# Kernel tuning notes

Measured on AMD Instinct MI355X. Metric: run time of the kernel, lower is better.

The kernel has to match this reference:

```python
"""Hybrid decoder block (DEPTH layers): parallel MLA + differential-attention branches, Griffin-style gated merge.

Inputs:
  x         (BATCH, SEQ, D_MODEL) float32   residual stream
  c         (BATCH, D_MODEL) float32        per-sequence conditioning vector
  positions (BATCH, SEQ) int32              token positions (rotary for MLA, ALiBi for diff-attn)
  per-layer weights stacked on a leading DEPTH axis.
Output:
  (BATCH, SEQ, D_MODEL) float32

Per layer:
  shift, scale, gate = c @ W_ada + b_ada
  h = RMSNorm_pre(x) * (1 + scale) + shift
  p = h @ W_in   (single combined projection; columns split among MLA q / kv-latent / rope-key,
                  diff-attn q / k / v, the two SiLU gate paths and the two merge gates)
  A = MLA(p) * silu(gate_A) @ W_oA ; B = DiffAttn(p) * silu(gate_B) @ W_oB
  y = (sigmoid(g_A) * A + sigmoid(g_B) * B) @ W_out
  x = x + gate * RMSNorm_post(y)
"""
import math
import jax, jax.numpy as jnp
from jax import lax

D_MODEL = 2048
BATCH = 2
SEQ = 4096
DEPTH = 1

MLA_HEADS = 8
MLA_NOPE = 128
MLA_ROPE = 64
MLA_V = 128
KV_RANK = 512
ROPE_THETA = 10000.0
MLA_WIDTH = MLA_HEADS * MLA_V

DIFF_HEADS = 8
DIFF_QK = 64
DIFF_V = 2 * DIFF_QK
DIFF_WIDTH = DIFF_HEADS * DIFF_V

Q_BLOCK = 128
EPS = 1e-6
NEG_INF = -1e30

SPLITS = (
    MLA_HEADS * (MLA_NOPE + MLA_ROPE),
    KV_RANK,
    MLA_ROPE,
    DIFF_HEADS * 2 * DIFF_QK,
    DIFF_HEADS * 2 * DIFF_QK,
    DIFF_WIDTH,
    MLA_WIDTH,
    DIFF_WIDTH,
    D_MODEL,
    D_MODEL,
)
IN_WIDTH = sum(SPLITS)


def rms_norm(x, g):
    xf = x.astype(jnp.float32)
    y = xf * lax.rsqrt(jnp.mean(xf * xf, axis=-1, keepdims=True) + EPS)
    return (y * g.astype(jnp.float32)).astype(x.dtype)


def rope(x, pos):
    half = x.shape[-1] // 2
    inv = ROPE_THETA ** (-jnp.arange(half, dtype=jnp.float32) / half)
    ang = pos.astype(jnp.float32)[..., None] * inv
    cos = jnp.cos(ang)[:, :, None, :]
    sin = jnp.sin(ang)[:, :, None, :]
    x1 = x[..., :half].astype(jnp.float32)
    x2 = x[..., half:].astype(jnp.float32)
    out = jnp.concatenate([x1 * cos - x2 * sin, x2 * cos + x1 * sin], axis=-1)
    return out.astype(x.dtype)


def mla_attention(q_nope, q_rope, k_nope, k_rope, v):
    B, S, H, dv = v.shape
    scale = (MLA_NOPE + MLA_ROPE) ** -0.5
    k_idx = jnp.arange(S)

    def block(i):
        start = i * Q_BLOCK
        qn = lax.dynamic_slice_in_dim(q_nope, start, Q_BLOCK, axis=1)
        qr = lax.dynamic_slice_in_dim(q_rope, start, Q_BLOCK, axis=1)
        s = (jnp.einsum('bqhd,bkhd->bhqk', qn, k_nope).astype(jnp.float32)
             + jnp.einsum('bqhd,bkd->bhqk', qr, k_rope).astype(jnp.float32)) * scale
        q_idx = start + jnp.arange(Q_BLOCK)
        causal = k_idx[None, :] <= q_idx[:, None]
        s = jnp.where(causal[None, None], s, NEG_INF)
        p = jax.nn.softmax(s, axis=-1)
        return jnp.einsum('bhqk,bkhd->bqhd', p.astype(v.dtype), v)

    out = lax.map(block, jnp.arange(S // Q_BLOCK))
    return out.transpose(1, 0, 2, 3, 4).reshape(B, S, H, dv)


def diff_attention(q, k, v, pos, lam):
    B, S, H, dv = v.shape
    scale = DIFF_QK ** -0.5
    slopes = 2.0 ** (-8.0 * jnp.arange(1, H + 1, dtype=jnp.float32) / H)
    posf = pos.astype(jnp.float32)
    k_idx = jnp.arange(S)

    def block(i):
        start = i * Q_BLOCK
        qb = lax.dynamic_slice_in_dim(q, start, Q_BLOCK, axis=1)
        pq = lax.dynamic_slice_in_dim(posf, start, Q_BLOCK, axis=1)
        s = jnp.einsum('bqhcd,bkhcd->bchqk', qb, k).astype(jnp.float32) * scale
        dist = jnp.abs(pq[:, :, None] - posf[:, None, :])
        s = s - slopes[None, None, :, None, None] * dist[:, None, None]
        q_idx = start + jnp.arange(Q_BLOCK)
        causal = k_idx[None, :] <= q_idx[:, None]
        s = jnp.where(causal[None, None, None], s, NEG_INF)
        p = jax.nn.softmax(s, axis=-1)
        a = p[:, 0] - lam * p[:, 1]
        return jnp.einsum('bhqk,bkhd->bqhd', a.astype(v.dtype), v)

    out = lax.map(block, jnp.arange(S // Q_BLOCK))
    return out.transpose(1, 0, 2, 3, 4).reshape(B, S, H, dv)


def setup_inputs(seed: int = 0) -> dict:
    key = jax.random.key(seed)
    ks = jax.random.split(key, 20)
    f32 = jnp.float32

    def w(k, shape, fan_in, mult=1.0):
        return jax.random.normal(k, shape, f32) * (mult * fan_in ** -0.5)

    def gain(k, shape):
        return 1.0 + 0.02 * jax.random.normal(k, shape, f32)

    x = jax.random.normal(ks[0], (BATCH, SEQ, D_MODEL), f32)
    c = jax.random.normal(ks[1], (BATCH, D_MODEL), f32)
    positions = jnp.broadcast_to(jnp.arange(SEQ, dtype=jnp.int32)[None, :], (BATCH, SEQ))
    return {
        "x": x,
        "c": c,
        "positions": positions,
        "w_ada": w(ks[2], (DEPTH, D_MODEL, 3 * D_MODEL), D_MODEL, 0.2),
        "b_ada": 0.01 * jax.random.normal(ks[3], (DEPTH, 3 * D_MODEL), f32),
        "g_pre": gain(ks[4], (DEPTH, D_MODEL)),
        "w_in": w(ks[5], (DEPTH, D_MODEL, IN_WIDTH), D_MODEL),
        "g_kv": gain(ks[6], (DEPTH, KV_RANK)),
        "w_ukv": w(ks[7], (DEPTH, KV_RANK, MLA_HEADS * (MLA_NOPE + MLA_V)), KV_RANK),
        "lambda_q1": 0.1 * jax.random.normal(ks[8], (DEPTH, DIFF_QK), f32),
        "lambda_k1": 0.1 * jax.random.normal(ks[9], (DEPTH, DIFF_QK), f32),
        "lambda_q2": 0.1 * jax.random.normal(ks[10], (DEPTH, DIFF_QK), f32),
        "lambda_k2": 0.1 * jax.random.normal(ks[11], (DEPTH, DIFF_QK), f32),
        "g_subln": gain(ks[12], (DEPTH, DIFF_V)),
        "w_o_mla": w(ks[13], (DEPTH, MLA_WIDTH, D_MODEL), MLA_WIDTH),
        "w_o_diff": w(ks[14], (DEPTH, DIFF_WIDTH, D_MODEL), DIFF_WIDTH),
        "w_out": w(ks[15], (DEPTH, D_MODEL, D_MODEL), D_MODEL),
        "g_post": gain(ks[16], (DEPTH, D_MODEL)),
    }


def reference(x, c, positions, w_ada, b_ada, g_pre, w_in, g_kv, w_ukv,
              lambda_q1, lambda_k1, lambda_q2, lambda_k2, g_subln,
              w_o_mla, w_o_diff, w_out, g_post):
    B, S, _ = x.shape
    split_points = []
    acc = 0
    for n in SPLITS[:-1]:
        acc += n
        split_points.append(acc)

    for l in range(DEPTH):
        lambda_init = 0.8 - 0.6 * math.exp(-0.3 * l)

        ada = c @ w_ada[l] + b_ada[l]
        shift, scale, gate = jnp.split(ada, 3, axis=-1)
        h = rms_norm(x, g_pre[l]) * (1.0 + scale[:, None]) + shift[:, None]

        proj = h @ w_in[l]
        (q_mla, c_kv, k_rope, q_diff, k_diff, v_diff,
         gate_mla, gate_diff, mg_mla, mg_diff) = jnp.split(proj, split_points, axis=-1)

        q_mla = q_mla.reshape(B, S, MLA_HEADS, MLA_NOPE + MLA_ROPE)
        q_nope = q_mla[..., :MLA_NOPE]
        q_rope = rope(q_mla[..., MLA_NOPE:], positions)
        kv = rms_norm(c_kv, g_kv[l]) @ w_ukv[l]
        kv = kv.reshape(B, S, MLA_HEADS, MLA_NOPE + MLA_V)
        k_nope = kv[..., :MLA_NOPE]
        v_mla = kv[..., MLA_NOPE:]
        k_rope = rope(k_rope[:, :, None, :], positions)[:, :, 0]
        o_mla = mla_attention(q_nope, q_rope, k_nope, k_rope, v_mla).reshape(B, S, MLA_WIDTH)
        y_mla = (o_mla * jax.nn.silu(gate_mla)) @ w_o_mla[l]

        lam = (jnp.exp(jnp.sum(lambda_q1[l].astype(jnp.float32) * lambda_k1[l].astype(jnp.float32)))
               - jnp.exp(jnp.sum(lambda_q2[l].astype(jnp.float32) * lambda_k2[l].astype(jnp.float32)))
               + lambda_init)
        qd = q_diff.reshape(B, S, DIFF_HEADS, 2, DIFF_QK)
        kd = k_diff.reshape(B, S, DIFF_HEADS, 2, DIFF_QK)
        vd = v_diff.reshape(B, S, DIFF_HEADS, DIFF_V)
        o_diff = diff_attention(qd, kd, vd, positions, lam)
        o_diff = (rms_norm(o_diff, g_subln[l]) * (1.0 - lambda_init)).reshape(B, S, DIFF_WIDTH)
        y_diff = (o_diff * jax.nn.silu(gate_diff)) @ w_o_diff[l]

        merged = jax.nn.sigmoid(mg_mla) * y_mla + jax.nn.sigmoid(mg_diff) * y_diff
        y = merged @ w_out[l]

        x = x + gate[:, None] * rms_norm(y, g_post[l])
    return x
```

## Files before the change

kernel.hip:

```cpp
#include <hip/hip_runtime.h>
#include <hip/hip_cooperative_groups.h>
#include <cstdio>
#include <cstdint>
namespace pg8 {
#define PG8_LAS __attribute__((address_space(3)))
typedef unsigned short bf16_t;
typedef short bf16x8 __attribute__((ext_vector_type(8)));
typedef float f32x4 __attribute__((ext_vector_type(4)));
typedef unsigned u32x4 __attribute__((ext_vector_type(4)));
constexpr int BM = 256, BK = 64, HALF = 128, HTB = HALF * BK * 2  , STAGE_BYTES = 8 * HTB, NXCD = 8, WGM = 8;

__host__ __device__ __forceinline__ int lds_byte(int r, int c) { const int st = (r >> 4) * 2 + (c >> 5), rr = r & 15, cc = c & 31, ob = rr * 64 + cc * 2; return st * 1024 + (ob ^ (((ob >> 9) & 1) << 5)); }
__host__ __device__ __forceinline__ void stage_rc(int b, int& R, int& C) { const int st = b / 1024, sb = b % 1024, swz = sb ^ (((sb >> 9) & 1) << 5); R = (st >> 1) * 16 + swz / 64; C = (st & 1) * 32 + (swz % 64) / 2; }
__host__ __device__ __forceinline__ int perm32(int rho) { const int n = rho >> 4, i = rho & 15; return 8 * (i >> 2) + 4 * n + (i & 3); }

struct Unit { int pm, pn; };
struct Gemm { const bf16_t* A; const bf16_t* Bt; int M, N, K; };

struct StaticOrder {
    int nM, nN, nwg, G, c;
    __host__ __device__ void init(int M, int N, int G_, int c_) { nM = M / BM; nN = N / BM; nwg = nM * nN; G = G_; c = c_; }
    __host__ __device__ bool next(int i, Unit& u) const {
        const long L = (long)i * G + c; if (L >= nwg) return false;
        int wgid = (int)L; { const int q = nwg / NXCD, r = nwg % NXCD, xcd = wgid % NXCD, off = wgid / NXCD; wgid = (xcd < r ? xcd * (q + 1) : r * (q + 1) + (xcd - r) * q) + off; }
        const int nig = WGM * nN, gid = wgid / nig, fm = gid * WGM, gsz = (nM - fm) < WGM ? (nM - fm) : WGM;
        u.pm = fm + ((wgid % nig) % gsz); u.pn = (wgid % nig) / gsz; return true;
    }
    __device__ __forceinline__ void a_ready(const Unit&) const {}
    __device__ __forceinline__ void done(const Unit&) const {}
};

__device__ __forceinline__ unsigned cvt_pk_bf16(float lo, float hi) { unsigned r; asm volatile("v_cvt_pk_bf16_f32 %0, %1, %2" : "=v"(r) : "v"(lo), "v"(hi)); return r; }
template <class Epi, class Sched, bool ALIGN_EPI = false, bool SP2 = false>
__device__ __forceinline__ void gemm_phase(PG8_LAS unsigned char* lds, const Gemm g, const Sched& S, const Epi& E) {
    int tid_ = threadIdx.x; asm volatile("" : "+v"(tid_));
    const int tid = tid_, wid = __builtin_amdgcn_readfirstlane(tid >> 6), lane = tid & 63, wr = wid >> 2, wc = wid & 3, fr = lane & 15, fq = lane >> 4;
    const int K = g.K, nt = K / BK;
    unsigned voffA[2], voffB[2];
#pragma unroll
    for (int i = 0; i < 2; ++i) { int R, C; stage_rc(tid * 16 + i * 8192, R, C); const int Rb = Epi::PERM ? ((R & ~31) + perm32(R & 31)) : R;
        voffA[i] = (unsigned)(R * K + C) * 2u; voffB[i] = (unsigned)(Rb * K + C) * 2u; }
    const size_t kstep = (size_t)(BK * 2);
    const size_t hstep = (size_t)HALF * K * 2;
    const size_t tstep = 2 * hstep;
    const unsigned ldsw = (unsigned)wid * 1024u;
    const int aoff = lds_byte(wr * 64 + fr, fq * 8), boff = lds_byte(wc * 32 + fr, fq * 8);
#define PG8_SA(b, h) (((b) * 2 + (h)) * HTB)
#define PG8_SB(b, h) ((4 + (b) * 2 + (h)) * HTB)
#define PG8_STAGE(bufoff, gbase, voff) do { _Pragma("unroll") for (int _i = 0; _i < 2; ++_i) \
        __builtin_amdgcn_global_load_lds((const unsigned*)((const char*)(gbase) + (voff)[_i]), (PG8_LAS unsigned*)(lds + (bufoff) + ldsw + _i * 8192), 16, 0, 0); } while (0)
#define PG8_LDA(dst, b, h) do { _Pragma("unroll") for (int m = 0; m < 4; ++m) _Pragma("unroll") for (int k = 0; k < 2; ++k) dst[m][k] = *(const PG8_LAS bf16x8*)(lds + PG8_SA(b, h) + aoff + m * 2048 + k * 1024); } while (0)
#define PG8_LDB(dst, b, h) do { _Pragma("unroll") for (int n = 0; n < 2; ++n) _Pragma("unroll") for (int k = 0; k < 2; ++k) dst[n][k] = *(const PG8_LAS bf16x8*)(lds + PG8_SB(b, h) + boff + n * 2048 + k * 1024); } while (0)
#define PG8_MMA(ai, bj, At, Bt) do { __builtin_amdgcn_s_setprio(1); _Pragma("unroll") for (int m = 0; m < 4; ++m) _Pragma("unroll") for (int n = 0; n < 2; ++n) _Pragma("unroll") for (int k = 0; k < 2; ++k) \
        acc[ai][bj][m][n] = __builtin_amdgcn_mfma_f32_16x16x32_bf16(Bt[n][k], At[m][k], acc[ai][bj][m][n], 0, 0, 0); __builtin_amdgcn_s_setprio(0); } while (0)
#define PG8_WAIT_V(n) asm volatile("s_waitcnt vmcnt(" #n ")" ::: "memory")
#define PG8_WAIT_L(n) asm volatile("s_waitcnt lgkmcnt(" #n ")" ::: "memory")
#define PG8_BAR __builtin_amdgcn_s_barrier()
#define PG8_SCHED __builtin_amdgcn_sched_barrier(0)
    Unit cur, nxt; int ui = 0;
    if (!S.next(0, cur)) return;
    f32x4 acc[2][2][4][2];
#pragma unroll
    for (int a = 0; a < 2; ++a)
#pragma unroll
        for (int b = 0; b < 2; ++b)
#pragma unroll
            for (int m = 0; m < 4; ++m)
#pragma unroll
                for (int n = 0; n < 2; ++n) acc[a][b][m][n] = (f32x4){0.f, 0.f, 0.f, 0.f};
    bf16x8 At[4][2], B0[2][2], B1[2][2];
    const char* cA = (const char*)g.A + (size_t)cur.pm * tstep; const char* cB = (const char*)g.Bt + (size_t)cur.pn * tstep;
    S.a_ready(cur);
    if constexpr (SP2) {
        PG8_STAGE(PG8_SB(0, 0), cB, voffB); PG8_STAGE(PG8_SB(0, 1), cB + hstep, voffB); PG8_STAGE(PG8_SA(0, 0), cA, voffA); PG8_STAGE(PG8_SA(0, 1), cA + hstep, voffA);
        if (wr == 1) PG8_BAR;
        PG8_WAIT_V(2); PG8_BAR;
        PG8_STAGE(PG8_SB(1, 0), cB + kstep, voffB); PG8_STAGE(PG8_SA(1, 0), cA + kstep, voffA); PG8_STAGE(PG8_SB(1, 1), cB + hstep + kstep, voffB);
        PG8_WAIT_V(6); PG8_BAR;
    } else {
        PG8_STAGE(PG8_SB(0, 0), cB, voffB); PG8_STAGE(PG8_SA(0, 0), cA, voffA); PG8_STAGE(PG8_SB(0, 1), cB + hstep, voffB); PG8_STAGE(PG8_SA(0, 1), cA + hstep, voffA);
        if (wr == 1) PG8_BAR;
        PG8_WAIT_V(4); PG8_BAR;
        PG8_STAGE(PG8_SB(1, 0), cB + kstep, voffB); PG8_STAGE(PG8_SA(1, 0), cA + kstep, voffA); PG8_STAGE(PG8_SB(1, 1), cB + hstep + kstep, voffB);
        PG8_WAIT_V(6); PG8_BAR;
    }
    for (;;) {
        const bool has_next = S.next(ui + 1, nxt);
        const char* nA = has_next ? (const char*)g.A + (size_t)nxt.pm * tstep : cA; const char* nB = has_next ? (const char*)g.Bt + (size_t)nxt.pn * tstep : cB;
        for (int t = 0; t < nt; t += 2) {
            const bool last = (t == nt - 2);
            const char* a1 = cA + (size_t)(t + 1) * kstep;
            const char* a2 = last ? nA : cA + (size_t)(t + 2) * kstep; const char* b2 = last ? nB : cB + (size_t)(t + 2) * kstep;
            const char* a3 = a2 + kstep; const char* b3 = b2 + kstep;
            if (last && has_next) S.a_ready(nxt);
            if constexpr (SP2) {
            PG8_LDB(B0, 0, 0); PG8_LDB(B1, 0, 1); PG8_SCHED; PG8_LDA(At, 0, 0); PG8_STAGE(PG8_SA(1, 1), a1 + hstep, voffA);
            PG8_WAIT_V(8); PG8_WAIT_L(0); PG8_BAR; PG8_MMA(0, 0, At, B0); PG8_MMA(0, 1, At, B1); PG8_BAR; PG8_SCHED;
            PG8_LDA(At, 0, 1); PG8_STAGE(PG8_SB(0, 0), b2, voffB); PG8_STAGE(PG8_SB(0, 1), b2 + hstep, voffB); PG8_STAGE(PG8_SA(0, 0), a2, voffA);
            PG8_WAIT_V(8); PG8_WAIT_L(0); PG8_BAR; PG8_MMA(1, 0, At, B0); PG8_MMA(1, 1, At, B1); PG8_BAR; PG8_SCHED;
            PG8_LDB(B0, 1, 0); PG8_LDB(B1, 1, 1); PG8_SCHED; PG8_LDA(At, 1, 0); PG8_STAGE(PG8_SA(0, 1), a2 + hstep, voffA);
            PG8_WAIT_V(8); PG8_WAIT_L(0); PG8_BAR; PG8_MMA(0, 0, At, B0); PG8_MMA(0, 1, At, B1); PG8_BAR; PG8_SCHED;
            PG8_LDA(At, 1, 1); PG8_STAGE(PG8_SB(1, 0), b3, voffB); PG8_STAGE(PG8_SB(1, 1), b3 + hstep, voffB); PG8_STAGE(PG8_SA(1, 0), a3, voffA);
            PG8_WAIT_V(8); PG8_WAIT_L(0); PG8_BAR; PG8_MMA(1, 0, At, B0); PG8_MMA(1, 1, At, B1); PG8_BAR; PG8_SCHED;
            } else {
            PG8_LDB(B0, 0, 0); PG8_SCHED; PG8_LDA(At, 0, 0); PG8_STAGE(PG8_SA(1, 1), a1 + hstep, voffA);
            PG8_WAIT_L(8); PG8_BAR; PG8_WAIT_L(0); PG8_MMA(0, 0, At, B0); PG8_BAR; PG8_SCHED;
            PG8_LDB(B1, 0, 1); PG8_STAGE(PG8_SB(0, 0), b2, voffB);
            PG8_BAR; PG8_WAIT_L(0); PG8_MMA(0, 1, At, B1); PG8_BAR;
            PG8_LDA(At, 0, 1); PG8_STAGE(PG8_SA(0, 0), a2, voffA);
            PG8_BAR; PG8_WAIT_L(0); PG8_MMA(1, 0, At, B0); PG8_BAR; PG8_SCHED;
            PG8_STAGE(PG8_SB(0, 1), b2 + hstep, voffB);
            PG8_WAIT_V(6); PG8_BAR; PG8_MMA(1, 1, At, B1); PG8_BAR;
            PG8_LDB(B0, 1, 0); PG8_SCHED; PG8_LDA(At, 1, 0); PG8_STAGE(PG8_SA(0, 1), a2 + hstep, voffA);
            PG8_WAIT_L(8); PG8_BAR; PG8_WAIT_L(0); PG8_MMA(0, 0, At, B0); PG8_BAR; PG8_SCHED;
            PG8_LDB(B1, 1, 1); PG8_STAGE(PG8_SB(1, 0), b3, voffB);
            PG8_BAR; PG8_WAIT_L(0); PG8_MMA(0, 1, At, B1); PG8_BAR;
            PG8_LDA(At, 1, 1); PG8_STAGE(PG8_SA(1, 0), a3, voffA);
            PG8_BAR; PG8_WAIT_L(0); PG8_MMA(1, 0, At, B0); PG8_BAR; PG8_SCHED;
            PG8_STAGE(PG8_SB(1, 1), b3 + hstep, voffB);
            PG8_WAIT_V(6); PG8_BAR; PG8_MMA(1, 1, At, B1); PG8_BAR;
            }
        }
        if constexpr (ALIGN_EPI) { if (wr == 0) PG8_BAR; }
        if constexpr (!Epi::AFTER_DRAIN) { E(acc, cur, wr, wc, fr, fq); S.done(cur); }
        if (!has_next) break;
#pragma unroll
        for (int a = 0; a < 2; ++a)
// ... 182 lines not shown
    static constexpr bool PERM = true, AFTER_DRAIN = false;
    bf16_t* Y; const bf16_t* S;
    __device__ __forceinline__ void operator()(const f32x4 (&acc)[2][2][4][2], const Unit& u, int wr, int wc, int fr, int fq) const {
        const int rowb = u.pm * 256 + wr * 64 + fr, colb = u.pn * 256 + wc * 32 + 8 * fq;
#pragma unroll
        for (int ai = 0; ai < 2; ++ai)
#pragma unroll
            for (int m = 0; m < 4; ++m)
#pragma unroll
                for (int bj = 0; bj < 2; ++bj) { const size_t off = (size_t)(rowb + ai * 128 + m * 16) * DM + colb + bj * 128;
                    const u32x4 g = *(const u32x4*)(S + off); f32x4 v0 = acc[ai][bj][m][0], v1 = acc[ai][bj][m][1];
                    v0[0] *= bflo(g.x); v0[1] *= bfhi(g.x); v0[2] *= bflo(g.y); v0[3] *= bfhi(g.y); v1[0] *= bflo(g.z); v1[1] *= bfhi(g.z); v1[2] *= bflo(g.w); v1[3] *= bfhi(g.w);
                    st8(Y + off, v0, v1); }
    }
};
struct EpiO2 {
    static constexpr bool PERM = true, AFTER_DRAIN = false;
    const bf16_t* Y; const bf16_t* S; bf16_t* MG;
    __device__ __forceinline__ void operator()(const f32x4 (&acc)[2][2][4][2], const Unit& u, int wr, int wc, int fr, int fq) const {
        const int rowb = u.pm * 256 + wr * 64 + fr, colb = u.pn * 256 + wc * 32 + 8 * fq;
#pragma unroll
        for (int ai = 0; ai < 2; ++ai)
#pragma unroll
            for (int m = 0; m < 4; ++m)
#pragma unroll
                for (int bj = 0; bj < 2; ++bj) { const size_t off = (size_t)(rowb + ai * 128 + m * 16) * DM + colb + bj * 128;
                    const u32x4 g = *(const u32x4*)(S + off); f32x4 v0 = acc[ai][bj][m][0], v1 = acc[ai][bj][m][1];
                    const u32x4 yy = *(const u32x4*)(Y + off); const f32x4 y0 = {bflo(yy.x), bfhi(yy.x), bflo(yy.y), bfhi(yy.y)}, y1 = {bflo(yy.z), bfhi(yy.z), bflo(yy.w), bfhi(yy.w)};
                    v0[0] = y0[0] + v0[0] * bflo(g.x); v0[1] = y0[1] + v0[1] * bfhi(g.x); v0[2] = y0[2] + v0[2] * bflo(g.y); v0[3] = y0[3] + v0[3] * bfhi(g.y);
                    v1[0] = y1[0] + v1[0] * bflo(g.z); v1[1] = y1[1] + v1[1] * bfhi(g.z); v1[2] = y1[2] + v1[2] * bflo(g.w); v1[3] = y1[3] + v1[3] * bfhi(g.w);
                    st8(MG + off, v0, v1); }
    }
};
struct EpiOut {
    static constexpr bool PERM = true, AFTER_DRAIN = false;
    bf16_t* Y; float* ssq;
    __device__ __forceinline__ void operator()(const f32x4 (&acc)[2][2][4][2], const Unit& u, int wr, int wc, int fr, int fq) const {
        const int rowb = u.pm * 256 + wr * 64 + fr, colb = u.pn * 256 + wc * 32 + 8 * fq;
#pragma unroll
        for (int ai = 0; ai < 2; ++ai)
#pragma unroll
            for (int m = 0; m < 4; ++m) { const int row = rowb + ai * 128 + m * 16; float s = 0.f;
#pragma unroll
                for (int bj = 0; bj < 2; ++bj) { const size_t off = (size_t)row * DM + colb + bj * 128; const f32x4 v0 = acc[ai][bj][m][0], v1 = acc[ai][bj][m][1];
                    s += (v0[0] * v0[0] + v0[1] * v0[1]) + (v0[2] * v0[2] + v0[3] * v0[3]) + (v1[0] * v1[0] + v1[1] * v1[1]) + (v1[2] * v1[2] + v1[3] * v1[3]);
                    st8(Y + off, v0, v1); }
                s += __shfl_xor(s, 16); s += __shfl_xor(s, 32);
                if (fq == 0) atomicAdd(ssq + row, s); }
    }
};
}

namespace att {
constexpr int KBUF = 25600, VBUF = 20480, VROW = 320;
constexpr int OFF_K = 0, OFF_V = 2 * KBUF, OFF_POS = OFF_V + 2 * VBUF, OFF_WSF = OFF_POS + 512, OFF_END = OFF_WSF + 8 * 256;
static_assert(OFF_END <= LDS_MAIN, "attention LDS");
constexpr float NEG = -1e30f;
struct Ptrs { const bf16_t *QM, *KM, *VM, *QD, *KD, *VD, *GM, *GD; bf16_t *OM, *OD; const int* pos; const float* gsub; float lam; };
__device__ __forceinline__ int crow(int r, int hi) { return (r & 3) + 8 * (r >> 2) + 4 * hi; }
__device__ __forceinline__ float xmax(float v) { const unsigned u = __float_as_uint(v); auto rr = __builtin_amdgcn_permlane32_swap(u, u, false, false); return fmaxf(__uint_as_float(rr[0]), __uint_as_float(rr[1])); }
__device__ __forceinline__ float xsum(float v) { const unsigned u = __float_as_uint(v); auto rr = __builtin_amdgcn_permlane32_swap(u, u, false, false); return __uint_as_float(rr[0]) + __uint_as_float(rr[1]); }
__device__ __forceinline__ s16x4 vtr(const LAS unsigned char* p) { return __builtin_bit_cast(s16x4, __builtin_amdgcn_ds_read_tr16_b64_v4i16((LAS s16x4*)p)); }
__device__ __forceinline__ bf16x8 pack8(const f32x16& p, int s) {
    u32x4 w; w.x = pk2(p[8 * s + 0], p[8 * s + 1]); w.y = pk2(p[8 * s + 2], p[8 * s + 3]); w.z = pk2(p[8 * s + 4], p[8 * s + 5]); w.w = pk2(p[8 * s + 6], p[8 * s + 7]);
    return __builtin_bit_cast(bf16x8, w);
}
// ... 110 lines not shown
            for (int s2 = 0; s2 < 2; ++s2) {
                const bf16x8 pa = pack8(p, s2);
#pragma unroll
                for (int db = 0; db < 4; ++db) {
                    const s16x4 lo = vlo[s2 * 4 + db], hh = vhi[s2 * 4 + db];
                    const bf16x8 vb = (bf16x8){lo[0], lo[1], lo[2], lo[3], hh[0], hh[1], hh[2], hh[3]};
                    o[db] = __builtin_amdgcn_mfma_f32_32x32x16_bf16(pa, vb, o[db], 0, 0, 0);
                }
            }
        }
        if (j + 1 < NT && !(dry & 4)) ATT_WRITE(bf ^ 1);
    }
#undef ATT_LOAD
#undef ATT_WRITE
    int q0e = q0w, r32e = r32, hie = hi; asm volatile("" : "+s"(q0e), "+v"(r32e), "+v"(hie));
    if (dry) { if (dry & 1) asm volatile("" :: "v"(qf[0]), "v"(qf[ND - 1])); else asm volatile("" :: "v"(o[0]), "v"(o[1]), "v"(o[2]), "v"(o[3]), "v"(lrun)); return; }
    float lt = xsum(lrun);
    if (hie == 0) wsf[32 + r32e] = 1.0f / lt;
    f32x4 li[4];
#pragma unroll
    for (int g = 0; g < 4; ++g) li[g] = *(const LAS f32x4*)(wsf + 32 + 8 * g + 4 * hie);
    constexpr int SROW = 272;
    if (MLA) {
        __syncthreads();
        LAS unsigned char* stg = lds + wid * (32 * SROW);
#pragma unroll
        for (int r = 0; r < 16; ++r)
#pragma unroll
            for (int db = 0; db < 4; ++db) *(LAS bf16_t*)(stg + crow(r, hie) * SROW + (32 * db + r32e) * 2) = (bf16_t)f2bf(o[db][r] * li[r >> 2][r & 3]);
        asm volatile("s_waitcnt lgkmcnt(0)" ::: "memory");
#pragma unroll
        for (int i = 0; i < 8; ++i) { const int idx = i * 64 + lane, row = idx >> 4, ch = idx & 15;
            const u32x4 ov = *(const LAS u32x4*)(stg + row * SROW + ch * 16);
            const size_t off = (tokb + q0e + row) * 1024 + h * 128 + ch * 8;
            const u32x4 g = *(const u32x4*)(P.GM + off);
            u32x4 w; w.x = pk2(bflo(ov.x) * bflo(g.x), bfhi(ov.x) * bfhi(g.x)); w.y = pk2(bflo(ov.y) * bflo(g.y), bfhi(ov.y) * bfhi(g.y));
            w.z = pk2(bflo(ov.z) * bflo(g.z), bfhi(ov.z) * bfhi(g.z)); w.w = pk2(bflo(ov.w) * bflo(g.w), bfhi(ov.w) * bfhi(g.w));
            *(u32x4*)(P.OM + off) = w; }
    } else {
        LAS float* comb = (LAS float*)lds;
        __syncthreads();
        if (c == 1) {
#pragma unroll
            for (int r = 0; r < 16; ++r)
#pragma unroll
                for (int db = 0; db < 4; ++db) comb[((rg * 16 + r) * 2 + hie) * 128 + db * 32 + r32e] = o[db][r] * li[r >> 2][r & 3];
        }
        __syncthreads();
        if (c == 0) {
            float gs[4];
#pragma unroll
            for (int db = 0; db < 4; ++db) gs[db] = P.gsub[32 * db + r32e] * (1.0f - LAMBDA_INIT);
#pragma unroll
            for (int r = 0; r < 16; ++r)
#pragma unroll
                for (int db = 0; db < 4; ++db) o[db][r] = o[db][r] * li[r >> 2][r & 3] - P.lam * comb[((rg * 16 + r) * 2 + hie) * 128 + db * 32 + r32e];
            asm volatile("s_waitcnt lgkmcnt(0)" ::: "memory");
            LAS unsigned char* stg = lds + rg * 16384;
#pragma unroll
            for (int r = 0; r < 16; ++r) { float ss = 0.f;
#pragma unroll
                for (int db = 0; db < 4; ++db) ss += o[db][r] * o[db][r];
                ss += __shfl_xor(ss, 1); ss += __shfl_xor(ss, 2); ss += __shfl_xor(ss, 4); ss += __shfl_xor(ss, 8); ss += __shfl_xor(ss, 16);
                const float rstd = rsqrtf(ss * (1.0f / 128.0f) + EPS);
#pragma unroll
                for (int db = 0; db < 4; ++db) *(LAS bf16_t*)(stg + crow(r, hie) * SROW + (32 * db + r32e) * 2) = (bf16_t)f2bf(o[db][r] * rstd * gs[db]); }
            asm volatile("s_waitcnt lgkmcnt(0)" ::: "memory");
#pragma unroll
            for (int i = 0; i < 8; ++i) { const int idx = i * 64 + lane, row = idx >> 4, ch = idx & 15;
                const u32x4 ov = *(const LAS u32x4*)(stg + row * SROW + ch * 16);
                const size_t off = (tokb + q0e + row) * 1024 + h * 128 + ch * 8;
                const u32x4 g = *(const u32x4*)(P.GD + off);
                u32x4 w; w.x = pk2(bflo(ov.x) * bflo(g.x), bfhi(ov.x) * bfhi(g.x)); w.y = pk2(bflo(ov.y) * bflo(g.y), bfhi(ov.y) * bfhi(g.y));
                w.z = pk2(bflo(ov.z) * bflo(g.z), bfhi(ov.z) * bfhi(g.z)); w.w = pk2(bflo(ov.w) * bflo(g.w), bfhi(ov.w) * bfhi(g.w));
                *(u32x4*)(P.OD + off) = w; }
        }
    }
}
}

#define XB_TMO      128
#define XB_XCNT(j)  (256  + 64 * (j))
#define XB_XSUB(j)  (1280 + 64 * (j))
#define XB_XGEN(j)  (2304 + 64 * (j))
#define XB_TOP      3328
#define XB_TOPGEN   3392
#define XCD_BAR_WORDS 3456
#define XB_SPIN_CAP (1u << 18)

__device__ __forceinline__ unsigned xb_ld(unsigned* p)              { return __hip_atomic_load(p, __ATOMIC_RELAXED, __HIP_MEMORY_SCOPE_AGENT); }
__device__ __forceinline__ unsigned xb_add(unsigned* p, unsigned v) { return __hip_atomic_fetch_add(p, v, __ATOMIC_RELAXED, __HIP_MEMORY_SCOPE_AGENT); }
__device__ __forceinline__ unsigned xb_xcc_id() { return (unsigned)__builtin_amdgcn_s_getreg((3 << 11) | 20) & 0xFu; }
#define XB_SPIN(cond, bar) do { unsigned _sp = 0; while (cond) { __builtin_amdgcn_s_sleep(1); \
    if ((++_sp & 255u) == 0u) { if (xb_ld(&(bar)[XB_TMO])) break; if (_sp > XB_SPIN_CAP) { atomicAdd(&(bar)[XB_TMO], 1u); break; } } } } while (0)

struct XcdBarrier {
    unsigned* bar; unsigned x;
    volatile LAS unsigned* st;
};

__device__ __forceinline__ XcdBarrier xcd_barrier_post(unsigned* bar, volatile LAS unsigned* st) {
    XcdBarrier b; b.bar = bar; b.x = xb_xcc_id(); b.st = st;
    if (threadIdx.x == 0) (void)xb_add(&bar[XB_XCNT(b.x)], 1u);
    return b;
}
__device__ __forceinline__ void xcd_barrier_complete(unsigned* bar, unsigned x, unsigned& nloc, unsigned& nx) {
    const unsigned G = gridDim.x * gridDim.y * gridDim.z;
    unsigned sum, cnt, mine, sp = 0u;
// ... 7 lines not shown
    }
    nloc = mine > 0u ? mine : 1u; nx = cnt > 0u ? cnt : 1u;
}

__device__ __forceinline__ void xcd_barrier(const XcdBarrier& b) {
    asm volatile("s_waitcnt vmcnt(0)" ::: "memory");
    __syncthreads();
    if (threadIdx.x == 0) {
        unsigned* bar = b.bar;
        __builtin_amdgcn_s_waitcnt(0);
        unsigned nloc = b.st[0], nx = b.st[1];
        if (nloc == 0u) { xcd_barrier_complete(bar, b.x, nloc, nx); b.st[0] = nloc; b.st[1] = nx; }
        const unsigned old = xb_add(&bar[XB_XSUB(b.x)], 1u);
        const unsigned gen = old / nloc;
        if (old + 1u == (gen + 1u) * nloc) {
            __builtin_amdgcn_fence(__ATOMIC_RELEASE, "agent");
            asm volatile("s_waitcnt vmcnt(0)" ::: "memory");
            const unsigned og = xb_add(&bar[XB_TOP], 1u);
            const unsigned tg = og / nx;
            if (og + 1u == (tg + 1u) * nx) xb_add(&bar[XB_TOPGEN], 1u);
            else XB_SPIN(xb_ld(&bar[XB_TOPGEN]) == tg, bar);
            __builtin_amdgcn_fence(__ATOMIC_ACQUIRE, "agent");
            xb_add(&bar[XB_XGEN(b.x)], 1u);
            asm volatile("s_waitcnt vmcnt(0)" ::: "memory");
        } else {
            XB_SPIN(xb_ld(&bar[XB_XGEN(b.x)]) == gen, bar);
            __builtin_amdgcn_fence(__ATOMIC_ACQUIRE, "agent");
            asm volatile("s_waitcnt vmcnt(0)" ::: "memory");
        }
    }
    __syncthreads();
}

struct TrDesc { const float* W; bf16_t* WT; const float* gk; int K, N, k0, n0, mode; };
__device__ __forceinline__ void tr_load(const TrDesc& d, float (&vv)[32], int lane) {
    int sc = d.n0 + (lane & 31); if (d.mode == 1) sc = vsrc_in(sc);
    const float* src = d.W + (size_t)(d.k0 + (lane >> 5)) * d.N + (sc < 0 ? 0 : sc);
    const size_t step = (size_t)2 * d.N;
#pragma unroll
    for (int i = 0; i < 32; ++i) { const float v = src[i * step]; vv[i] = (sc < 0) ? 0.f : v; }
}
__device__ __forceinline__ void tr_store(const TrDesc& d, const float (&vv)[32], LAS float* scr, int lane) {
#pragma unroll
    for (int i = 0; i < 32; ++i) { const int kk = 2 * i + (lane >> 5); float v = vv[i];
        if (d.mode == 2) v *= d.gk[d.k0 + kk];
        scr[kk * 33 + (lane & 31)] = v; }
    asm volatile("s_waitcnt lgkmcnt(0)" ::: "memory");
    const int c = lane & 7;
#pragma unroll
    for (int j = 0; j < 4; ++j) { const int n = (lane >> 3) + 8 * j; const LAS float* sp = scr + (8 * c) * 33 + n;
        u32x4 o; o.x = pk2(sp[0 * 33], sp[1 * 33]); o.y = pk2(sp[2 * 33], sp[3 * 33]); o.z = pk2(sp[4 * 33], sp[5 * 33]); o.w = pk2(sp[6 * 33], sp[7 * 33]);
        *(u32x4*)(d.WT + (size_t)(d.n0 + n) * d.K + d.k0 + 8 * c) = o; }
    asm volatile("s_waitcnt lgkmcnt(0)" ::: "memory");
}

struct Args {
    const float *x, *c; const int* pos; const float *w_ada, *b_ada, *g_pre, *w_in, *g_kv, *w_ukv, *lq1, *lk1, *lq2, *lk2, *g_subln, *w_o_mla, *w_o_diff, *w_out, *g_post;
    float* out; unsigned char* ws;
};

__global__ void __launch_bounds__(512, 2) fwd_kernel(Args A) {
    extern __shared__ __attribute__((aligned(16))) unsigned char lds_raw[];
    LAS unsigned char* lds = (LAS unsigned char*)lds_raw;
    cg::grid_group grid = cg::this_grid();
    if (A.ws == nullptr) grid.sync();
    { volatile LAS unsigned* st0 = (volatile LAS unsigned*)(lds + LDS_MISC + 64); if (threadIdx.x < 2) st0[threadIdx.x] = 0u; }
    __syncthreads();
    const XcdBarrier xbar = xcd_barrier_post((unsigned*)(A.ws + WS_CTL) + CTL_BAR, (volatile LAS unsigned*)(lds + LDS_MISC + 64));
#if PROBE_DUP == 9
#define GRID_SYNC() do { xcd_barrier(xbar); xcd_barrier(xbar); } while (0)
#else
#define GRID_SYNC() xcd_barrier(xbar)
#endif
    const int G = gridDim.x, NGW = G * 8;
#define PHASE_IDS() int tid = threadIdx.x; asm volatile("" : "+v"(tid)); const int lane = tid & 63, wave = __builtin_amdgcn_readfirstlane(tid >> 6), gw = blockIdx.x * 8 + wave; (void)lane; (void)gw
    unsigned char* ws = A.ws;
    float* ctl = (float*)(ws + WS_CTL);
    float* ssqc = ctl + CTL_SSQC; float* ssqy = ctl + CTL_SSQY; float* ada = ctl + CTL_ADA; unsigned* queue = (unsigned*)(ctl + CTL_QUEUE);
    float* ropec = (float*)(ws + WS_ROPE); float* ropes = ropec + MTOK * 32;
    bf16_t *WUKV = (bf16_t*)(ws + WS_WUKV), *WOM = (bf16_t*)(ws + WS_WOM), *WOD = (bf16_t*)(ws + WS_WOD), *WOUT = (bf16_t*)(ws + WS_WOUT), *WIN = (bf16_t*)(ws + WS_WIN);
    bf16_t *H = (bf16_t*)(ws + WS_H), *MG = (bf16_t*)(ws + WS_H);
    bf16_t *QM = (bf16_t*)(ws + WS_QM), *CKV = (bf16_t*)(ws + WS_CKV), *KM = (bf16_t*)(ws + WS_KM), *VM = (bf16_t*)(ws + WS_VM);
    bf16_t *QD = (bf16_t*)(ws + WS_QD), *KD = (bf16_t*)(ws + WS_KD), *VD = (bf16_t*)(ws + WS_VD), *GM = (bf16_t*)(ws + WS_GM), *GD = (bf16_t*)(ws + WS_GD);
    bf16_t *SM = (bf16_t*)(ws + WS_SM), *SD = (bf16_t*)(ws + WS_SD), *OM = (bf16_t*)(ws + WS_OA), *OD = (bf16_t*)(ws + WS_OA + 16 * MiB);
    bf16_t* Y = (bf16_t*)(ws + WS_Y);

    {
        PHASE_IDS();
#if PROBE_DUP == 0
#define P0SKIP(rep) ((rep) ? PROBE_DRY : 0)
        for (int rep = 0; rep < 2; ++rep) { float* ada_ = rep ? ctl + 65536 : ada;
#else
#define P0SKIP(rep) 0
        { float* ada_ = ada; const int rep = 0; (void)rep;
#endif
        LAS float* scr = (LAS float*)(lds + wave * 8448);
        constexpr int I_IN = 32 * (INWP / 32), I_UKV = 8 * 64, I_OM = 16 * 64, I_OD = 16 * 64, I_OUT = 32 * 64, I_ADA = 96 * 32;
        constexpr int NTR = I_IN + I_UKV + I_OM + I_OD + I_OUT;
        if (!(P0SKIP(rep) & 1))
        for (int r = gw; r < I_ADA; r += NGW) {
            const int cb = r % 96, kc = r / 96, j = cb * 64 + lane, k0 = kc * 64; float a0 = 0.f, a1 = 0.f;
#pragma unroll
            for (int k = 0; k < 64; ++k) { const float w = A.w_ada[(size_t)(k0 + k) * 6144 + j]; a0 += A.c[k0 + k] * w; a1 += A.c[DM + k0 + k] * w; }
            atomicAdd(ada_ + j, a0); atomicAdd(ada_ + 6144 + j, a1);
        }
#define TR_DECODE(d, it_) do { int r_ = (it_); \
            if (r_ < I_IN) { d.W = A.w_in; d.WT = WIN; d.gk = nullptr; d.K = DM; d.N = INW; d.mode = 1; d.k0 = 64 * (r_ % 32); d.n0 = 32 * (r_ / 32); } \
            else if ((r_ -= I_IN) < I_UKV) { d.W = A.w_ukv; d.WT = WUKV; d.gk = A.g_kv; d.K = 512; d.N = 2048; d.mode = 2; d.k0 = 64 * (r_ % 8); d.n0 = 32 * (r_ / 8); } \
            else if ((r_ -= I_UKV) < I_OM) { d.W = A.w_o_mla; d.WT = WOM; d.gk = nullptr; d.K = 1024; d.N = 2048; d.mode = 0; d.k0 = 64 * (r_ % 16); d.n0 = 32 * (r_ / 16); } \
            else if ((r_ -= I_OM) < I_OD) { d.W = A.w_o_diff; d.WT = WOD; d.gk = nullptr; d.K = 1024; d.N = 2048; d.mode = 0; d.k0 = 64 * (r_ % 16); d.n0 = 32 * (r_ / 16); } \
            else { r_ -= I_OD; d.W = A.w_out; d.WT = WOUT; d.gk = nullptr; d.K = 2048; d.N = 2048; d.mode = 0; d.k0 = 64 * (r_ % 32); d.n0 = 32 * (r_ / 32); } } while (0)
        if (!(P0SKIP(rep) & 2)) {
            float va[32], vb[32]; TrDesc da, db; int it = gw;
            if (it < NTR) { TR_DECODE(da, it); tr_load(da, va, lane); }
            while (it < NTR) {
                const int i1 = it + NGW, i2 = it + 2 * NGW;
                if (i1 < NTR) { TR_DECODE(db, i1); tr_load(db, vb, lane); }
                tr_store(da, va, scr, lane);
                if (i1 >= NTR) break;
                if (i2 < NTR) { TR_DECODE(da, i2); tr_load(da, va, lane); }
                tr_store(db, vb, scr, lane);
                it = i2;
            }
        }
#undef TR_DECODE
        if (!(P0SKIP(rep) & 4)) {
            LAS float* invt = (LAS float*)(lds + 8 * 8448);
            __syncthreads();
            if (tid < 32) invt[tid] = powf(10000.0f, -(float)tid / 32.0f);
            __syncthreads();
            for (int e = blockIdx.x * 512 + tid; e < MTOK * 32; e += G * 512) {
                const int t = e >> 5, i = e & 31;
                const float ang = (float)A.pos[t] * invt[i];
                const float k = rintf(ang * 0.6366197723675814f);
                float r = fmaf(-k, 1.5703125f, ang); r = fmaf(-k, 4.837512969970703125e-4f, r); r = fmaf(-k, 7.54978995489188216e-8f, r);
                const float r2 = r * r;
                const float sn = r + r * r2 * (-1.6666667163e-1f + r2 * (8.3333337680e-3f + r2 * (-1.9841270114e-4f + r2 * 2.7557314297e-6f)));
                const float cs = 1.0f + r2 * (-0.5f + r2 * (4.1666667908e-2f + r2 * (-1.3888889225e-3f + r2 * (2.4801587642e-5f + r2 * -2.7557314297e-7f))));
                const int qd = ((int)k) & 3;
                const float s_ = (qd == 0) ? sn : (qd == 1) ? cs : (qd == 2) ? -sn : -cs;
                const float c_ = (qd == 0) ? cs : (qd == 1) ? -sn : (qd == 2) ? -cs : sn;
                ropec[e] = c_; ropes[e] = s_;
            }
        }
// ... 59 lines not shown
        if (STATIC_PLAN && G == 256) {
            const int x = blockIdx.x & 7, k = blockIdx.x >> 3;
            if (k < 16) { const int bh = 2 * x + (k >> 3), i = k & 7;
                att::attn_unit<true>(lds, bh >> 3, bh & 7, 15 - i, P, rep ? PROBE_DRY : 0);
                att::attn_unit<true>(lds, bh >> 3, bh & 7, i, P, rep ? PROBE_DRY : 0);
            } else { const int j = k - 16;
#pragma unroll 1
                for (int u = 0; u < 4; ++u) { const int bh = 2 * x + (u & 1), qb = (u < 2) ? 31 - j : j;
                    att::attn_unit<false>(lds, bh >> 3, bh & 7, qb, P, rep ? PROBE_DRY : 0); }
            }
        } else
        for (;;) {
            __syncthreads();
            if (tid == 0) *qslot = atomicAdd(queue + rep, 1u);
            __syncthreads();
            int rem = (int)*qslot;
            if (rem >= 768) break;
            int type = -1, qb = 0;
            for (int cv = 160; cv >= 3; --cv) {
                if (cv % 10 == 0) { if (rem < 16) { type = 0; qb = cv / 10 - 1; break; } rem -= 16; }
                if (cv % 3 == 0 && cv <= 96) { if (rem < 16) { type = 1; qb = cv / 3 - 1; break; } rem -= 16; }
            }
            const int b = rem >> 3, h = rem & 7;
            if (type == 0) att::attn_unit<true>(lds, b, h, qb, P, rep ? PROBE_DRY : 0);
            else att::attn_unit<false>(lds, b, h, qb, P, rep ? PROBE_DRY : 0);
        }
        __syncthreads();
    }
#endif
    GRID_SYNC();

    {
        pg8::StaticOrder S; S.init(MTOK, DM, G, (int)blockIdx.x);
        { pg8::Gemm g{OM, WOM, MTOK, DM, 1024}; epi::EpiO1 E{Y, SM}; pg8::gemm_phase<epi::EpiO1, pg8::StaticOrder, true, true>(lds, g, S, E); }
        __syncthreads();
        { pg8::Gemm g{OD, WOD, MTOK, DM, 1024}; epi::EpiO2 E{Y, SD, MG}; pg8::gemm_phase<epi::EpiO2, pg8::StaticOrder, true, true>(lds, g, S, E); }
    }
    GRID_SYNC();

    {
        pg8::Gemm g{MG, WOUT, MTOK, DM, DM}; pg8::StaticOrder S; S.init(MTOK, DM, G, (int)blockIdx.x);
        epi::EpiOut E{Y, ssqy};
        pg8::gemm_phase<epi::EpiOut, pg8::StaticOrder, true, true>(lds, g, S, E);
    }
    GRID_SYNC();

    {
        PHASE_IDS();
        LAS float* gg = (LAS float*)lds;
        for (int e = tid; e < 2 * DM; e += 512) { const int b = e >> 11, n = e & 2047; gg[e] = (ada[b * 6144 + 4096 + n] + A.b_ada[4096 + n]) * A.g_post[n]; }
        __syncthreads();
        for (int m = gw; m < MTOK; m += NGW) {
            const int b = m >> 12; const float rstd = rsqrtf(ssqy[m] * (1.0f / DM) + EPS);
            const f32x4* xr = (const f32x4*)(A.x + (size_t)m * DM) + lane; const u32x2* yr = (const u32x2*)(Y + (size_t)m * DM) + lane; f32x4* orow = (f32x4*)(A.out + (size_t)m * DM) + lane;
#pragma unroll
            for (int j = 0; j < 8; ++j) { const f32x4 g4 = *(const LAS f32x4*)(gg + b * DM + 256 * j + 4 * lane); const u32x2 yy = yr[64 * j]; const f32x4 y4 = {bflo(yy.x), bfhi(yy.x), bflo(yy.y), bfhi(yy.y)};
                orow[64 * j] = xr[64 * j] + y4 * g4 * rstd; }
        }
    }
}

extern "C" void kernel_launch(void* const* d_in, const int* in_sizes, int n_in, void* d_out, int out_size, void* d_ws, size_t ws_size, hipStream_t stream) {
    static int grid_blocks = 0;
    if (grid_blocks == 0) {
        if (n_in != 18 || in_sizes[0] != MTOK * DM || out_size != MTOK * DM || ws_size < WS_END) { fprintf(stderr, "kernel_launch: unexpected shapes (n_in %d, in0 %d, out %d, ws %zu)\n", n_in, n_in > 0 ? in_sizes[0] : -1, out_size, ws_size); grid_blocks = -1; return; }
        int dev = 0, cus = 0, per_cu = 0;
        (void)hipGetDevice(&dev); (void)hipDeviceGetAttribute(&cus, hipDeviceAttributeMultiprocessorCount, dev);
        if (hipFuncSetAttribute((const void*)fwd_kernel, hipFuncAttributeMaxDynamicSharedMemorySize, LDS_BYTES) != hipSuccess) { fprintf(stderr, "kernel_launch: hipFuncSetAttribute failed\n"); grid_blocks = -1; return; }
        if (hipOccupancyMaxActiveBlocksPerMultiprocessor(&per_cu, (const void*)fwd_kernel, 512, LDS_BYTES) != hipSuccess || per_cu < 1) { fprintf(stderr, "kernel_launch: occupancy query says %d\n", per_cu); per_cu = 1; }
// ... 15 lines not shown
```

Measured before the change: 993.2 us.

## Fuse MLA and diff output projections into one K-concatenated GEMM with mid-loop rescale

The two output-projection GEMMs (MLA and diff branches, K=1024 each) become a single GEMM with K=2048. Both attention outputs are written into one interleaved buffer and both weight transposes go into one concatenated weight. A mid-loop hook at the K midpoint rescales the accumulator by SM/SD, so the final epilogue multiply by SD yields the correctly gated sum of both branches. This removes one epilogue pass, the intermediate Y read/write and a sync between the phases. The cost is extra global loads of SM and SD inside the main loop, and a per-element reciprocal that can lose accuracy or blow up if a SD gate value is near zero.

```diff
diff --git a/kernel.hip b/kernel.hip
--- a/kernel.hip
+++ b/kernel.hip
@@ -31,8 +31,9 @@
 };
 
 __device__ __forceinline__ unsigned cvt_pk_bf16(float lo, float hi) { unsigned r; asm volatile("v_cvt_pk_bf16_f32 %0, %1, %2" : "=v"(r) : "v"(lo), "v"(hi)); return r; }
-template <class Epi, class Sched, bool ALIGN_EPI = false, bool SP2 = false>
-__device__ __forceinline__ void gemm_phase(PG8_LAS unsigned char* lds, const Gemm g, const Sched& S, const Epi& E) {
+struct NoHook { static constexpr bool ON = false; static constexpr int T = 0; template <class A_> __device__ __forceinline__ void mid(A_&, const Unit&, int, int, int, int) const {} };
+template <class Epi, class Sched, bool ALIGN_EPI = false, bool SP2 = false, class Hook = NoHook>
+__device__ __forceinline__ void gemm_phase(PG8_LAS unsigned char* lds, const Gemm g, const Sched& S, const Epi& E, const Hook& H = Hook()) {
     int tid_ = threadIdx.x; asm volatile("" : "+v"(tid_));
     const int tid = tid_, wid = __builtin_amdgcn_readfirstlane(tid >> 6), lane = tid & 63, wr = wid >> 2, wc = wid & 3, fr = lane & 15, fq = lane >> 4;
     const int K = g.K, nt = K / BK;
@@ -93,6 +94,7 @@
             const char* a2 = last ? nA : cA + (size_t)(t + 2) * kstep; const char* b2 = last ? nB : cB + (size_t)(t + 2) * kstep;
             const char* a3 = a2 + kstep; const char* b3 = b2 + kstep;
             if (last && has_next) S.a_ready(nxt);
+            if constexpr (Hook::ON) { if (t == Hook::T) H.mid(acc, cur, wr, wc, fr, fq); }
             if constexpr (SP2) {
             PG8_LDB(B0, 0, 0); PG8_LDB(B1, 0, 1); PG8_SCHED; PG8_LDA(At, 0, 0); PG8_STAGE(PG8_SA(1, 1), a1 + hstep, voffA);
             PG8_WAIT_V(8); PG8_WAIT_L(0); PG8_BAR; PG8_MMA(0, 0, At, B0); PG8_MMA(0, 1, At, B1); PG8_BAR; PG8_SCHED;
@@ -341,6 +343,43 @@
                     st8(MG + off, v0, v1); }
     }
 };
+struct HookMerge {
+    static constexpr bool ON = true; static constexpr int T = 16;
+    const bf16_t *SMp, *SDp;
+    __device__ __forceinline__ void mid(f32x4 (&acc)[2][2][4][2], const Unit& u, int wr, int wc, int fr, int fq) const {
+        int rowb = u.pm * 256 + wr * 64 + fr, colb = u.pn * 256 + wc * 32 + 8 * fq;
+        asm volatile("" : "+v"(rowb), "+v"(colb));
+#pragma unroll
+        for (int ai = 0; ai < 2; ++ai)
+#pragma unroll
+            for (int m = 0; m < 4; ++m) {
+#pragma unroll
+                for (int bj = 0; bj < 2; ++bj) { const size_t off = (size_t)(rowb + ai * 128 + m * 16) * DM + colb + bj * 128;
+                    const u32x4 a = *(const u32x4*)(SMp + off), d = *(const u32x4*)(SDp + off);
+                    f32x4 r0, r1;
+                    r0[0] = bflo(a.x) * __builtin_amdgcn_rcpf(bflo(d.x)); r0[1] = bfhi(a.x) * __builtin_amdgcn_rcpf(bfhi(d.x)); r0[2] = bflo(a.y) * __builtin_amdgcn_rcpf(bflo(d.y)); r0[3] = bfhi(a.y) * __builtin_amdgcn_rcpf(bfhi(d.y));
+                    r1[0] = bflo(a.z) * __builtin_amdgcn_rcpf(bflo(d.z)); r1[1] = bfhi(a.z) * __builtin_amdgcn_rcpf(bfhi(d.z)); r1[2] = bflo(a.w) * __builtin_amdgcn_rcpf(bflo(d.w)); r1[3] = bfhi(a.w) * __builtin_amdgcn_rcpf(bfhi(d.w));
+                    acc[ai][bj][m][0] = acc[ai][bj][m][0] * r0; acc[ai][bj][m][1] = acc[ai][bj][m][1] * r1; }
+                if (m & 1) asm volatile("" ::: "memory");
+            }
+    }
+};
+struct EpiMerge {
+    static constexpr bool PERM = true, AFTER_DRAIN = false;
+    const bf16_t* S; bf16_t* MG;
+    __device__ __forceinline__ void operator()(const f32x4 (&acc)[2][2][4][2], const Unit& u, int wr, int wc, int fr, int fq) const {
+        const int rowb = u.pm * 256 + wr * 64 + fr, colb = u.pn * 256 + wc * 32 + 8 * fq;
+#pragma unroll
+        for (int ai = 0; ai < 2; ++ai)
+#pragma unroll
+            for (int m = 0; m < 4; ++m)
+#pragma unroll
+                for (int bj = 0; bj < 2; ++bj) { const size_t off = (size_t)(rowb + ai * 128 + m * 16) * DM + colb + bj * 128;
+                    const u32x4 g = *(const u32x4*)(S + off); f32x4 v0 = acc[ai][bj][m][0], v1 = acc[ai][bj][m][1];
+                    v0[0] *= bflo(g.x); v0[1] *= bfhi(g.x); v0[2] *= bflo(g.y); v0[3] *= bfhi(g.y); v1[0] *= bflo(g.z); v1[1] *= bfhi(g.z); v1[2] *= bflo(g.w); v1[3] *= bfhi(g.w);
+                    st8(MG + off, v0, v1); }
+    }
+};
 struct EpiOut {
     static constexpr bool PERM = true, AFTER_DRAIN = false;
     bf16_t* Y; float* ssq;
@@ -517,11 +556,11 @@
 #pragma unroll
         for (int i = 0; i < 8; ++i) { const int idx = i * 64 + lane, row = idx >> 4, ch = idx & 15;
             const u32x4 ov = *(const LAS u32x4*)(stg + row * SROW + ch * 16);
-            const size_t off = (tokb + q0e + row) * 1024 + h * 128 + ch * 8;
+            const size_t off = (tokb + q0e + row) * 1024 + h * 128 + ch * 8, offo = (tokb + q0e + row) * 2048 + h * 128 + ch * 8;
             const u32x4 g = *(const u32x4*)(P.GM + off);
             u32x4 w; w.x = pk2(bflo(ov.x) * bflo(g.x), bfhi(ov.x) * bfhi(g.x)); w.y = pk2(bflo(ov.y) * bflo(g.y), bfhi(ov.y) * bfhi(g.y));
             w.z = pk2(bflo(ov.z) * bflo(g.z), bfhi(ov.z) * bfhi(g.z)); w.w = pk2(bflo(ov.w) * bflo(g.w), bfhi(ov.w) * bfhi(g.w));
-            *(u32x4*)(P.OM + off) = w; }
+            *(u32x4*)(P.OM + offo) = w; }
     } else {
         LAS float* comb = (LAS float*)lds;
         __syncthreads();
@@ -554,11 +593,11 @@
 #pragma unroll
             for (int i = 0; i < 8; ++i) { const int idx = i * 64 + lane, row = idx >> 4, ch = idx & 15;
                 const u32x4 ov = *(const LAS u32x4*)(stg + row * SROW + ch * 16);
-                const size_t off = (tokb + q0e + row) * 1024 + h * 128 + ch * 8;
+                const size_t off = (tokb + q0e + row) * 1024 + h * 128 + ch * 8, offo = (tokb + q0e + row) * 2048 + 1024 + h * 128 + ch * 8;
                 const u32x4 g = *(const u32x4*)(P.GD + off);
                 u32x4 w; w.x = pk2(bflo(ov.x) * bflo(g.x), bfhi(ov.x) * bfhi(g.x)); w.y = pk2(bflo(ov.y) * bflo(g.y), bfhi(ov.y) * bfhi(g.y));
                 w.z = pk2(bflo(ov.z) * bflo(g.z), bfhi(ov.z) * bfhi(g.z)); w.w = pk2(bflo(ov.w) * bflo(g.w), bfhi(ov.w) * bfhi(g.w));
-                *(u32x4*)(P.OD + off) = w; }
+                *(u32x4*)(P.OD + offo) = w; }
         }
     }
 }
@@ -632,7 +671,7 @@
     __syncthreads();
 }
 
-struct TrDesc { const float* W; bf16_t* WT; const float* gk; int K, N, k0, n0, mode; };
+struct TrDesc { const float* W; bf16_t* WT; const float* gk; int K, N, k0, n0, mode, kd; };
 __device__ __forceinline__ void tr_load(const TrDesc& d, float (&vv)[32], int lane) {
     int sc = d.n0 + (lane & 31); if (d.mode == 1) sc = vsrc_in(sc);
     const float* src = d.W + (size_t)(d.k0 + (lane >> 5)) * d.N + (sc < 0 ? 0 : sc);
@@ -650,7 +689,7 @@
 #pragma unroll
     for (int j = 0; j < 4; ++j) { const int n = (lane >> 3) + 8 * j; const LAS float* sp = scr + (8 * c) * 33 + n;
         u32x4 o; o.x = pk2(sp[0 * 33], sp[1 * 33]); o.y = pk2(sp[2 * 33], sp[3 * 33]); o.z = pk2(sp[4 * 33], sp[5 * 33]); o.w = pk2(sp[6 * 33], sp[7 * 33]);
-        *(u32x4*)(d.WT + (size_t)(d.n0 + n) * d.K + d.k0 + 8 * c) = o; }
+        *(u32x4*)(d.WT + (size_t)(d.n0 + n) * d.K + d.kd + d.k0 + 8 * c) = o; }
     asm volatile("s_waitcnt lgkmcnt(0)" ::: "memory");
 }
 
@@ -682,7 +721,7 @@
     bf16_t *H = (bf16_t*)(ws + WS_H), *MG = (bf16_t*)(ws + WS_H);
     bf16_t *QM = (bf16_t*)(ws + WS_QM), *CKV = (bf16_t*)(ws + WS_CKV), *KM = (bf16_t*)(ws + WS_KM), *VM = (bf16_t*)(ws + WS_VM);
     bf16_t *QD = (bf16_t*)(ws + WS_QD), *KD = (bf16_t*)(ws + WS_KD), *VD = (bf16_t*)(ws + WS_VD), *GM = (bf16_t*)(ws + WS_GM), *GD = (bf16_t*)(ws + WS_GD);
-    bf16_t *SM = (bf16_t*)(ws + WS_SM), *SD = (bf16_t*)(ws + WS_SD), *OM = (bf16_t*)(ws + WS_OA), *OD = (bf16_t*)(ws + WS_OA + 16 * MiB);
+    bf16_t *SM = (bf16_t*)(ws + WS_SM), *SD = (bf16_t*)(ws + WS_SD), *OM = (bf16_t*)(ws + WS_OA), *OD = (bf16_t*)(ws + WS_OA);
     bf16_t* Y = (bf16_t*)(ws + WS_Y);
 
     {
@@ -705,11 +744,11 @@
             atomicAdd(ada_ + j, a0); atomicAdd(ada_ + 6144 + j, a1);
         }
 #define TR_DECODE(d, it_) do { int r_ = (it_); \
-            if (r_ < I_IN) { d.W = A.w_in; d.WT = WIN; d.gk = nullptr; d.K = DM; d.N = INW; d.mode = 1; d.k0 = 64 * (r_ % 32); d.n0 = 32 * (r_ / 32); } \
-            else if ((r_ -= I_IN) < I_UKV) { d.W = A.w_ukv; d.WT = WUKV; d.gk = A.g_kv; d.K = 512; d.N = 2048; d.mode = 2; d.k0 = 64 * (r_ % 8); d.n0 = 32 * (r_ / 8); } \
-            else if ((r_ -= I_UKV) < I_OM) { d.W = A.w_o_mla; d.WT = WOM; d.gk = nullptr; d.K = 1024; d.N = 2048; d.mode = 0; d.k0 = 64 * (r_ % 16); d.n0 = 32 * (r_ / 16); } \
-            else if ((r_ -= I_OM) < I_OD) { d.W = A.w_o_diff; d.WT = WOD; d.gk = nullptr; d.K = 1024; d.N = 2048; d.mode = 0; d.k0 = 64 * (r_ % 16); d.n0 = 32 * (r_ / 16); } \
-            else { r_ -= I_OD; d.W = A.w_out; d.WT = WOUT; d.gk = nullptr; d.K = 2048; d.N = 2048; d.mode = 0; d.k0 = 64 * (r_ % 32); d.n0 = 32 * (r_ / 32); } } while (0)
+            if (r_ < I_IN) { d.W = A.w_in; d.WT = WIN; d.gk = nullptr; d.kd = 0; d.K = DM; d.N = INW; d.mode = 1; d.k0 = 64 * (r_ % 32); d.n0 = 32 * (r_ / 32); } \
+            else if ((r_ -= I_IN) < I_UKV) { d.W = A.w_ukv; d.WT = WUKV; d.gk = A.g_kv; d.kd = 0; d.K = 512; d.N = 2048; d.mode = 2; d.k0 = 64 * (r_ % 8); d.n0 = 32 * (r_ / 8); } \
+            else if ((r_ -= I_UKV) < I_OM) { d.W = A.w_o_mla; d.WT = WOM; d.gk = nullptr; d.kd = 0; d.K = 2048; d.N = 2048; d.mode = 0; d.k0 = 64 * (r_ % 16); d.n0 = 32 * (r_ / 16); } \
+            else if ((r_ -= I_OM) < I_OD) { d.W = A.w_o_diff; d.WT = WOM; d.gk = nullptr; d.kd = 1024; d.K = 2048; d.N = 2048; d.mode = 0; d.k0 = 64 * (r_ % 16); d.n0 = 32 * (r_ / 16); } \
+            else { r_ -= I_OD; d.W = A.w_out; d.WT = WOUT; d.gk = nullptr; d.kd = 0; d.K = 2048; d.N = 2048; d.mode = 0; d.k0 = 64 * (r_ % 32); d.n0 = 32 * (r_ / 32); } } while (0)
         if (!(P0SKIP(rep) & 2)) {
             float va[32], vb[32]; TrDesc da, db; int it = gw;
             if (it < NTR) { TR_DECODE(da, it); tr_load(da, va, lane); }
@@ -835,9 +874,8 @@
 
     {
         pg8::StaticOrder S; S.init(MTOK, DM, G, (int)blockIdx.x);
-        { pg8::Gemm g{OM, WOM, MTOK, DM, 1024}; epi::EpiO1 E{Y, SM}; pg8::gemm_phase<epi::EpiO1, pg8::StaticOrder, true, true>(lds, g, S, E); }
-        __syncthreads();
-        { pg8::Gemm g{OD, WOD, MTOK, DM, 1024}; epi::EpiO2 E{Y, SD, MG}; pg8::gemm_phase<epi::EpiO2, pg8::StaticOrder, true, true>(lds, g, S, E); }
+        pg8::Gemm g{OM, WOM, MTOK, DM, 2048}; epi::EpiMerge E{SD, MG}; epi::HookMerge Hk{SM, SD};
+        pg8::gemm_phase<epi::EpiMerge, pg8::StaticOrder, true, true, epi::HookMerge>(lds, g, S, E, Hk);
     }
     GRID_SYNC();
 
```

After: 984.4 us. Within noise of the previous version (-0.9%).
